# Kernel optimization log

Hardware: AMD Instinct MI355X
Metric: run time of the kernel (lower is better)

## Reference

```python
"""One inference step of a 1-layer hybrid decoder trunk (Hymba-style parallel head groups).

Each layer: RMSNorm -> ONE combined input projection whose columns are split into
  [q (8 heads x 64) | k (2 kv heads x 64) | v (2 x 64) | RG-LRU x-branch (512) | RG-LRU gelu gate branch (512)]
  head group A: sliding-window (128) grouped-query attention with learned per-head sinks and ALiBi,
                computed in banded 128-query blocks (each block reads its own and the previous key block)
  head group B: Griffin recurrent branch: width-4 causal depthwise conv -> RG-LRU (lax.scan) -> * gelu(gate)
  concat [A (512) | B (512)] -> ONE output projection -> residual add
  RMSNorm -> SwiGLU FFN (hidden 2816) -> residual add
final RMSNorm.

Inputs:
  x_prompt   (BATCH, SEQ, D_MODEL)            new sequences, positions 0..SEQ-1
  x_sample   (DEC_BATCH, DEC_SEQ, D_MODEL)    new tokens at positions PAST_LEN..PAST_LEN+DEC_SEQ-1
  cache_k    (DEPTH, DEC_BATCH, WINDOW, N_KV_HEADS, HEAD_DIM)  keys of the last WINDOW past positions (oldest first)
  cache_v    (DEPTH, DEC_BATCH, WINDOW, N_KV_HEADS, HEAD_DIM)  values of the last WINDOW past positions
  state_conv (DEPTH, DEC_BATCH, CONV_W-1, LRU_W)   last 3 conv-input rows of the RG-LRU branch
  state_h    (DEPTH, DEC_BATCH, LRU_W)             RG-LRU hidden state after position PAST_LEN-1
  weights (leading DEPTH axis) and g_final (D_MODEL,)
Outputs (tuple):
  y_prompt        (BATCH, SEQ, D_MODEL)
  y_sample        (DEC_BATCH, DEC_SEQ, D_MODEL)
  new_k_prompt    (DEPTH, BATCH, WINDOW, N_KV_HEADS, HEAD_DIM)
  new_v_prompt    (DEPTH, BATCH, WINDOW, N_KV_HEADS, HEAD_DIM)
  new_conv_prompt (DEPTH, BATCH, CONV_W-1, LRU_W)
  new_h_prompt    (DEPTH, BATCH, LRU_W)
  new_k_sample    (DEPTH, DEC_BATCH, WINDOW, N_KV_HEADS, HEAD_DIM)
  new_v_sample    (DEPTH, DEC_BATCH, WINDOW, N_KV_HEADS, HEAD_DIM)
  new_conv_sample (DEPTH, DEC_BATCH, CONV_W-1, LRU_W)
  new_h_sample    (DEPTH, DEC_BATCH, LRU_W)
"""
import jax, jax.numpy as jnp
from jax import lax

D_MODEL = 1024
BATCH = 4
SEQ = 8192
DEPTH = 1
DEC_BATCH = 128
DEC_SEQ = 4

N_HEADS = 8
N_KV_HEADS = 2
HEAD_DIM = 64
GROUP = N_HEADS // N_KV_HEADS
ATTN_W = N_HEADS * HEAD_DIM
KV_W = N_KV_HEADS * HEAD_DIM
WINDOW = 128
LRU_W = D_MODEL // 2
LRU_BLOCKS = 8
LRU_BW = LRU_W // LRU_BLOCKS
CONV_W = 4
LRU_C = 8.0
MIX_W = ATTN_W + LRU_W
IN_W = ATTN_W + 2 * KV_W + 2 * LRU_W
Q_END = ATTN_W
K_END = Q_END + KV_W
V_END = K_END + KV_W
X_END = V_END + LRU_W
D_FF = -(-8 * D_MODEL // (3 * 256)) * 256
EPS = 1e-6
NEG = -1e30


def _rmsnorm(x, g):
    xf = x.astype(jnp.float32)
    y = xf * lax.rsqrt(jnp.mean(xf * xf, axis=-1, keepdims=True) + EPS) * g.astype(jnp.float32)
    return y.astype(x.dtype)


def _alibi_slopes():
    return jnp.exp2(-8.0 * jnp.arange(1, N_HEADS + 1, dtype=jnp.float32) / N_HEADS)


def _sink_attend(q, kb, vb, dist, sinks):
    s = jnp.einsum('bnqkgd,bnskd->bnkgqs', q, kb).astype(jnp.float32) * (HEAD_DIM ** -0.5)
    slopes = _alibi_slopes().reshape(N_KV_HEADS, GROUP, 1, 1)
    valid = ((dist >= 0) & (dist < WINDOW))[None, :, None, None]
    distf = dist.astype(jnp.float32)[None, :, None, None]
    s = jnp.where(valid, s - slopes * distf, NEG)
    sink = sinks.astype(jnp.float32).reshape(N_KV_HEADS, GROUP, 1, 1)
    m = jnp.maximum(jnp.max(s, axis=-1, keepdims=True), sink)
    p = jnp.exp(s - m)
    p = p / (jnp.sum(p, axis=-1, keepdims=True) + jnp.exp(sink - m))
    out = jnp.einsum('bnkgqs,bnskd->bnqkgd', p.astype(vb.dtype), vb)
    B, n, Tq = out.shape[:3]
    return out.reshape(B, n * Tq, ATTN_W)


def _attn_prompt(q, k, v, sinks):
    B, T = q.shape[:2]
    nb = T // WINDOW
    qb = q.reshape(B, nb, WINDOW, N_KV_HEADS, GROUP, HEAD_DIM)

    def band(t):
        tb = t.reshape(B, nb, WINDOW, N_KV_HEADS, HEAD_DIM)
        prev = jnp.pad(tb[:, :-1], ((0, 0), (1, 0), (0, 0), (0, 0), (0, 0)))
        return jnp.concatenate([prev, tb], axis=2)

    i = jnp.arange(WINDOW)[:, None]
    j = jnp.arange(2 * WINDOW)[None, :]
    d = WINDOW + i - j
    first = (jnp.arange(nb)[:, None, None] == 0) & (j[None] < WINDOW)
    dist = jnp.where(first, -1, d[None])
    out = _sink_attend(qb, band(k), band(v), dist, sinks)
    return out, k[:, -WINDOW:], v[:, -WINDOW:]


def _attn_sample(q, k, v, ck, cv, sinks):
    T = q.shape[1]
    kall = jnp.concatenate([ck.astype(k.dtype), k], axis=1)
    vall = jnp.concatenate([cv.astype(v.dtype), v], axis=1)
    i = jnp.arange(T)[:, None]
    j = jnp.arange(WINDOW + T)[None, :]
    dist = (WINDOW + i - j)[None]
    out = _sink_attend(q[:, None], kall[:, None], vall[:, None], dist, sinks)
    return out, kall[:, -WINDOW:], vall[:, -WINDOW:]


def _causal_conv(x, prefix, w, b):
    T = x.shape[1]
    xp = jnp.concatenate([prefix.astype(x.dtype), x], axis=1)
    out = b + w[0] * xp[:, 0:T]
    for kk in range(1, CONV_W):
        out = out + w[kk] * xp[:, kk:kk + T]
    return out, xp[:, T:]


def _block_diag(x, w, b):
    B, T = x.shape[:2]
    xr = x.reshape(B, T, LRU_BLOCKS, LRU_BW)
    return jnp.einsum('btnd,nde->btne', xr, w).reshape(B, T, LRU_W) + b


def _rg_lru(x, h0, w_a, b_a, w_i, b_i, lam):
    xf = x.astype(jnp.float32)
    r = jax.nn.sigmoid(_block_diag(x, w_a, b_a).astype(jnp.float32))
    ig = jax.nn.sigmoid(_block_diag(x, w_i, b_i).astype(jnp.float32))
    log_a = -LRU_C * r * jax.nn.softplus(-lam.astype(jnp.float32))
    a = jnp.exp(log_a)
    bterm = jnp.sqrt(-jnp.expm1(2.0 * log_a)) * (ig * xf)

    def step(h, ab):
        a_t, b_t = ab
        h = a_t * h + b_t
        return h, h

    h_last, hs = lax.scan(step, h0.astype(jnp.float32), (jnp.swapaxes(a, 0, 1), jnp.swapaxes(bterm, 0, 1)))
    return jnp.swapaxes(hs, 0, 1).astype(x.dtype), h_last


def _layer(x, mode, ck, cv, conv_prefix, h0, g_mix, w_in, b_in, attn_sinks, conv_w, conv_b,
           w_a, b_a, w_i, b_i, lam, w_out, b_out, g_ffn, w_ffn_in, w_ffn_out):
    B, T, _ = x.shape
    u = _rmsnorm(x, g_mix)
    z = u @ w_in + b_in
    q, k, v, xb, yb = jnp.split(z, [Q_END, K_END, V_END, X_END], axis=-1)
    q = q.reshape(B, T, N_KV_HEADS, GROUP, HEAD_DIM)
    k = k.reshape(B, T, N_KV_HEADS, HEAD_DIM)
    v = v.reshape(B, T, N_KV_HEADS, HEAD_DIM)
    if mode == 'prompt':
        attn, nk, nv = _attn_prompt(q, k, v, attn_sinks)
    else:
        attn, nk, nv = _attn_sample(q, k, v, ck, cv, attn_sinks)
    xc, nconv = _causal_conv(xb, conv_prefix, conv_w, conv_b)
    lru, nh = _rg_lru(xc, h0, w_a, b_a, w_i, b_i, lam)
    mix = jnp.concatenate([attn, lru * jax.nn.gelu(yb)], axis=-1)
    h = x + mix @ w_out + b_out
    gate, up = jnp.split(_rmsnorm(h, g_ffn) @ w_ffn_in, [D_FF], axis=-1)
    y = h + (jax.nn.silu(gate) * up) @ w_ffn_out
    return y, nk, nv, nconv, nh


def setup_inputs(seed: int = 0) -> dict:
    key = jax.random.key(seed)
    ks = jax.random.split(key, 23)

    def nrm(k, shape, scale):
        return jax.random.normal(k, shape, jnp.float32) * scale

    u = jax.random.uniform(ks[16], (DEPTH, LRU_W), jnp.float32, minval=0.9, maxval=0.999)
    return {
        'x_prompt': nrm(ks[0], (BATCH, SEQ, D_MODEL), 1.0),
        'x_sample': nrm(ks[1], (DEC_BATCH, DEC_SEQ, D_MODEL), 1.0),
        'cache_k': nrm(ks[2], (DEPTH, DEC_BATCH, WINDOW, N_KV_HEADS, HEAD_DIM), 1.0),
        'cache_v': nrm(ks[3], (DEPTH, DEC_BATCH, WINDOW, N_KV_HEADS, HEAD_DIM), 1.0),
        'state_conv': nrm(ks[4], (DEPTH, DEC_BATCH, CONV_W - 1, LRU_W), 1.0),
        'state_h': nrm(ks[5], (DEPTH, DEC_BATCH, LRU_W), 0.5),
        'g_mix': 1.0 + nrm(ks[6], (DEPTH, D_MODEL), 0.02),
        'w_in': nrm(ks[7], (DEPTH, D_MODEL, IN_W), D_MODEL ** -0.5),
        'b_in': nrm(ks[8], (DEPTH, IN_W), 0.02),
        'attn_sinks': nrm(ks[9], (DEPTH, N_HEADS), 0.5),
        'conv_w': nrm(ks[10], (DEPTH, CONV_W, LRU_W), CONV_W ** -0.5),
        'conv_b': nrm(ks[11], (DEPTH, LRU_W), 0.02),
        'w_a': nrm(ks[12], (DEPTH, LRU_BLOCKS, LRU_BW, LRU_BW), LRU_BW ** -0.5),
        'b_a': nrm(ks[13], (DEPTH, LRU_W), 0.02),
        'w_i': nrm(ks[14], (DEPTH, LRU_BLOCKS, LRU_BW, LRU_BW), LRU_BW ** -0.5),
        'b_i': nrm(ks[15], (DEPTH, LRU_W), 0.02),
        'lam': jnp.log(u) - jnp.log1p(-u),
        'w_out': nrm(ks[17], (DEPTH, MIX_W, D_MODEL), MIX_W ** -0.5),
        'b_out': nrm(ks[18], (DEPTH, D_MODEL), 0.02),
        'g_ffn': 1.0 + nrm(ks[19], (DEPTH, D_MODEL), 0.02),
        'w_ffn_in': nrm(ks[20], (DEPTH, D_MODEL, 2 * D_FF), D_MODEL ** -0.5),
        'w_ffn_out': nrm(ks[21], (DEPTH, D_FF, D_MODEL), D_FF ** -0.5),
        'g_final': 1.0 + nrm(ks[22], (D_MODEL,), 0.02),
    }


def reference(x_prompt, x_sample, cache_k, cache_v, state_conv, state_h, g_mix, w_in, b_in,
              attn_sinks, conv_w, conv_b, w_a, b_a, w_i, b_i, lam, w_out, b_out, g_ffn,
              w_ffn_in, w_ffn_out, g_final):
    yp, ys = x_prompt, x_sample
    pk, pv, pc, ph, sk, sv, sc, sh = [], [], [], [], [], [], [], []
    conv0 = jnp.zeros((x_prompt.shape[0], CONV_W - 1, LRU_W), x_prompt.dtype)
    h_zero = jnp.zeros((x_prompt.shape[0], LRU_W), jnp.float32)
    for l in range(DEPTH):
        lp = (g_mix[l], w_in[l], b_in[l], attn_sinks[l], conv_w[l], conv_b[l], w_a[l], b_a[l],
              w_i[l], b_i[l], lam[l], w_out[l], b_out[l], g_ffn[l], w_ffn_in[l], w_ffn_out[l])
        yp, k1, v1, c1, h1 = _layer(yp, 'prompt', None, None, conv0, h_zero, *lp)
        ys, k2, v2, c2, h2 = _layer(ys, 'sample', cache_k[l], cache_v[l], state_conv[l], state_h[l], *lp)
        pk.append(k1); pv.append(v1); pc.append(c1); ph.append(h1)
        sk.append(k2); sv.append(v2); sc.append(c2); sh.append(h2)
    y_prompt = _rmsnorm(yp, g_final)
    y_sample = _rmsnorm(ys, g_final)
    return (y_prompt, y_sample,
            jnp.stack(pk), jnp.stack(pv), jnp.stack(pc), jnp.stack(ph),
            jnp.stack(sk), jnp.stack(sv), jnp.stack(sc), jnp.stack(sh))
```

## Files before the change

kernel.hip:

```cpp
#include <hip/hip_runtime.h>
#include <hip/hip_cooperative_groups.h>
#include <cstdio>
#include <cstdint>
namespace cg = cooperative_groups;
namespace pg8 {
#define PG8_LAS __attribute__((address_space(3)))
typedef unsigned short bf16_t;
typedef short bf16x8 __attribute__((ext_vector_type(8)));
typedef float f32x4 __attribute__((ext_vector_type(4)));
typedef unsigned u32x4 __attribute__((ext_vector_type(4)));
constexpr int BM = 256, BK = 64, HALF = 128, HTB = HALF * BK * 2  , STAGE_BYTES = 8 * HTB, NXCD = 8, WGM = 8;

__host__ __device__ __forceinline__ int lds_byte(int r, int c) { const int st = (r >> 4) * 2 + (c >> 5), rr = r & 15, cc = c & 31, ob = rr * 64 + cc * 2; return st * 1024 + (ob ^ (((ob >> 9) & 1) << 5)); }
__host__ __device__ __forceinline__ void stage_rc(int b, int& R, int& C) { const int st = b / 1024, sb = b % 1024, swz = sb ^ (((sb >> 9) & 1) << 5); R = (st >> 1) * 16 + swz / 64; C = (st & 1) * 32 + (swz % 64) / 2; }
__host__ __device__ __forceinline__ int perm32(int rho) { const int n = rho >> 4, i = rho & 15; return 8 * (i >> 2) + 4 * n + (i & 3); }

struct Unit { int pm, pn; };
struct Gemm { const bf16_t* A; const bf16_t* Bt; int M, N, K; };

struct StaticOrder {
    int nM, nN, nwg, G, c;
    __host__ __device__ void init(int M, int N, int G_, int c_) { nM = M / BM; nN = N / BM; nwg = nM * nN; G = G_; c = c_; }
    __host__ __device__ bool next(int i, Unit& u) const {
        const long L = (long)i * G + c; if (L >= nwg) return false;
// ... 83 lines not shown
            PG8_LDA(At, 0, 1); PG8_STAGE(PG8_SA(0, 0), a2, voffA);
            PG8_BAR; PG8_WAIT_L(0); PG8_MMA(1, 0, At, B0); PG8_BAR; PG8_SCHED;
            PG8_STAGE(PG8_SB(0, 1), b2 + hstep, voffB);
            PG8_WAIT_V(6); PG8_BAR; PG8_MMA(1, 1, At, B1); PG8_BAR;
            PG8_LDB(B0, 1, 0); PG8_SCHED; PG8_LDA(At, 1, 0); PG8_STAGE(PG8_SA(0, 1), a2 + hstep, voffA);
            PG8_WAIT_L(8); PG8_BAR; PG8_WAIT_L(0); PG8_MMA(0, 0, At, B0); PG8_BAR; PG8_SCHED;
            PG8_LDB(B1, 1, 1); PG8_STAGE(PG8_SB(1, 0), b3, voffB);
            PG8_BAR; PG8_WAIT_L(0); PG8_MMA(0, 1, At, B1); PG8_BAR;
            PG8_LDA(At, 1, 1); PG8_STAGE(PG8_SA(1, 0), a3, voffA);
            PG8_BAR; PG8_WAIT_L(0); PG8_MMA(1, 0, At, B0); PG8_BAR; PG8_SCHED;
            PG8_STAGE(PG8_SB(1, 1), b3 + hstep, voffB);
            PG8_WAIT_V(6); PG8_BAR; PG8_MMA(1, 1, At, B1); PG8_BAR;
            }
        }
        if constexpr (ALIGN_EPI) { if (wr == 0) PG8_BAR; }
        if constexpr (!Epi::AFTER_DRAIN) { E(acc, cur, wr, wc, fr, fq); S.done(cur); }
        if (!has_next) break;
#pragma unroll
        for (int a = 0; a < 2; ++a)
#pragma unroll
            for (int b = 0; b < 2; ++b)
#pragma unroll
                for (int m = 0; m < 4; ++m)
#pragma unroll
                    for (int n = 0; n < 2; ++n) acc[a][b][m][n] = (f32x4){0.f, 0.f, 0.f, 0.f};
        cur = nxt; cA = nA; cB = nB; ++ui;
        if constexpr (ALIGN_EPI) { if (wr == 1) PG8_BAR; }
    }
    PG8_WAIT_V(0);
    if constexpr (!ALIGN_EPI) { if (wr == 0) PG8_BAR; }
    PG8_BAR;
    if constexpr (Epi::AFTER_DRAIN) { E.fused(acc, cur, wr, wc, fr, fq, lds, wid, lane); S.done(cur); }
#undef PG8_SA
#undef PG8_SB
#undef PG8_STAGE
#undef PG8_LDA
#undef PG8_LDB
#undef PG8_MMA
#undef PG8_WAIT_V
#undef PG8_WAIT_L
#undef PG8_BAR
#undef PG8_SCHED
}
}

#define LAS __attribute__((address_space(3)))
typedef unsigned short bf16;
typedef short bf16x8 __attribute__((ext_vector_type(8)));
typedef short s16x4 __attribute__((ext_vector_type(4)));
typedef float f32x4 __attribute__((ext_vector_type(4)));
typedef float f32x16 __attribute__((ext_vector_type(16)));
typedef unsigned u32x4 __attribute__((ext_vector_type(4)));
typedef unsigned u32x2 __attribute__((ext_vector_type(2)));

constexpr int D_MODEL = 1024, NPROMPT = 32768, NSAMPLE = 512, MROWS = NPROMPT + NSAMPLE;
constexpr int SEQ = 8192, IN_W = 1792, D_FF = 2816;
constexpr float EPS = 1e-6f, LOG2E = 1.4426950408889634f, QSCALE = 0.125f * LOG2E;
constexpr size_t O_YP = 0, O_YS = 33554432, O_KP = 34078720, O_VP = 34144256, O_CP = 34209792, O_HP = 34215936, O_KS = 34217984, O_VS = 36315136, O_CS = 38412288, O_HS = 38608896;
constexpr size_t MiB = 1u << 20;
constexpr size_t WS_WIN = 1 * MiB, WS_WOUT = 5 * MiB, WS_WFI = 7 * MiB, WS_WFO = 18 * MiB, WS_WA = 24 * MiB, WS_WI = 24 * MiB + 65536;
constexpr size_t WS_SUMA = 25 * MiB, WS_SUMB = 26 * MiB, WS_SS2 = 27 * MiB, WS_SS3 = 30 * MiB, WS_HB = 33 * MiB;
constexpr size_t WS_XN = 98 * MiB, WS_Q = 163 * MiB, WS_K = 196 * MiB, WS_V = 205 * MiB, WS_XB = 214 * MiB, WS_GY = 247 * MiB, WS_MIX = 280 * MiB, WS_ACT = 98 * MiB, WS_END = 345 * MiB;
constexpr int LDS_BYTES = 147456;

struct Params { const float* in[23]; float* out; unsigned char* ws; int ph_lo, ph_hi; };

__device__ __forceinline__ unsigned pk2(float lo, float hi) {
    typedef __bf16 bf2 __attribute__((ext_vector_type(2)));
    bf2 v; v.x = (__bf16)lo; v.y = (__bf16)hi; return __builtin_bit_cast(unsigned, v);
}
__device__ __forceinline__ unsigned short f2bf(float f) { return (unsigned short)(pk2(f, 0.f) & 0xffffu); }
__device__ __forceinline__ float bf2f(unsigned short b) { return __uint_as_float((unsigned)b << 16); }
__device__ __forceinline__ void store8(bf16* dst, f32x4 a, f32x4 b) {
    u32x4 w; w.x = pk2(a[0], a[1]); w.y = pk2(a[2], a[3]); w.z = pk2(b[0], b[1]); w.w = pk2(b[2], b[3]); *(u32x4*)dst = w;
}
__device__ __forceinline__ float fast_sigmoid(float x) { return __builtin_amdgcn_rcpf(1.0f + __expf(-x)); }
__device__ __forceinline__ float gelu_tanh(float x) { const float u = 0.7978845608028654f * (x + 0.044715f * x * x * x); return x * __builtin_amdgcn_rcpf(1.0f + __expf(-2.0f * u)); }
__device__ __forceinline__ float wave_sum(float v) {
#pragma unroll
    for (int o = 1; o < 64; o <<= 1) v += __shfl_xor(v, o);
    return v;
}
__device__ __forceinline__ float wave_max(float v) {
#pragma unroll
    for (int o = 1; o < 64; o <<= 1) v = fmaxf(v, __shfl_xor(v, o));
    return v;
}

using pg8::Unit;
struct Epi1 {
    static constexpr bool PERM = true, AFTER_DRAIN = false;
    const float* bias; bf16 *Q, *Kb, *Vb, *XB, *GY; float* out;
    __device__ __forceinline__ void operator()(const f32x4 (&acc)[2][2][4][2], const Unit& u, int wr, int wc, int fr, int fq) const {
        const int pn = u.pn;
#pragma unroll
        for (int bj = 0; bj < 2; ++bj) {
            const int gcol = pn * 256 + bj * 128 + wc * 32 + fq * 8;
            const f32x4 b0 = *(const f32x4*)(bias + gcol), b1 = *(const f32x4*)(bias + gcol + 4);
#pragma unroll
            for (int ai = 0; ai < 2; ++ai)
#pragma unroll
                for (int m = 0; m < 4; ++m) {
                    const int row = u.pm * 256 + ai * 128 + wr * 64 + m * 16 + fr;
                    f32x4 v0 = acc[ai][bj][m][0] + b0, v1 = acc[ai][bj][m][1] + b1;
                    if (pn < 2) {
                        store8(Q + (size_t)row * 512 + gcol, v0 * QSCALE, v1 * QSCALE);
                    } else if (pn == 2) {
                        const int c = wc * 32 + fq * 8;
                        store8((bj == 0 ? Kb : Vb) + (size_t)row * 128 + c, v0, v1);
                        float* o = nullptr;
                        if (row < NPROMPT) { const int t = row & 8191; if (t >= 8064) o = out + (bj == 0 ? O_KP : O_VP) + ((size_t)((row >> 13) * 128 + (t - 8064)) * 128 + c); }
                        else { const int r = row - NPROMPT; o = out + (bj == 0 ? O_KS : O_VS) + ((size_t)((r >> 2) * 128 + 124 + (r & 3)) * 128 + c); }
                        if (o) { *(f32x4*)o = v0; *(f32x4*)(o + 4) = v1; }
                    } else if (pn < 5) {
                        const int c = gcol - 768;
                        store8(XB + (size_t)row * 512 + c, v0, v1);
                        float* o = nullptr;
                        if (row < NPROMPT) { const int t = row & 8191; if (t >= 8189) o = out + O_CP + ((size_t)((row >> 13) * 3 + (t - 8189)) * 512 + c); }
                        else { const int r = row - NPROMPT, i = r & 3; if (i >= 1) o = out + O_CS + ((size_t)((r >> 2) * 3 + (i - 1)) * 512 + c); }
                        if (o) { *(f32x4*)o = v0; *(f32x4*)(o + 4) = v1; }
                    } else {
                        const int c = gcol - 1280;
#pragma unroll
                        for (int j = 0; j < 4; ++j) { v0[j] = gelu_tanh(v0[j]); v1[j] = gelu_tanh(v1[j]); }
                        store8(GY + (size_t)row * 512 + c, v0, v1);
                    }
                }
        }
    }
};
struct Epi2 {
    static constexpr bool PERM = false, AFTER_DRAIN = false;
    const float *xp, *xs, *bias; float* out; bf16* Hb; float* SS;
    __device__ __forceinline__ void operator()(const f32x4 (&acc)[2][2][4][2], const Unit& u, int wr, int wc, int fr, int fq) const {
        const int col0 = u.pn * 256 + wc * 32 + 4 * fq;
        f32x4 bv[2][2];
#pragma unroll
        for (int bj = 0; bj < 2; ++bj)
#pragma unroll
            for (int n = 0; n < 2; ++n) bv[bj][n] = *(const f32x4*)(bias + col0 + bj * 128 + n * 16);
#pragma unroll
        for (int ai = 0; ai < 2; ++ai)
#pragma unroll
            for (int m = 0; m < 4; ++m) {
                const int row = u.pm * 256 + ai * 128 + wr * 64 + m * 16 + fr;
                const float* xrow = row < NPROMPT ? xp + (size_t)row * 1024 : xs + (size_t)(row - NPROMPT) * 1024;
                float s = 0.f;
#pragma unroll
                for (int bj = 0; bj < 2; ++bj)
#pragma unroll
                    for (int n = 0; n < 2; ++n) {
                        const int c = col0 + bj * 128 + n * 16;
                        const f32x4 hv = acc[ai][bj][m][n] + bv[bj][n] + *(const f32x4*)(xrow + c);
                        *(f32x4*)(out + (size_t)row * 1024 + c) = hv;
                        u32x2 w; w.x = pk2(hv[0], hv[1]); w.y = pk2(hv[2], hv[3]); *(u32x2*)(Hb + (size_t)row * 1024 + c) = w;
                        s += (hv[0] * hv[0] + hv[1] * hv[1]) + (hv[2] * hv[2] + hv[3] * hv[3]);
                    }
                s += __shfl_xor(s, 16); s += __shfl_xor(s, 32);
                if (fq == 0) SS[(size_t)row * 16 + u.pn * 4 + wc] = s;
            }
    }
};
struct Epi3 {
    static constexpr bool PERM = true, AFTER_DRAIN = false;
    const float* SS; bf16* ACT;
    __device__ __forceinline__ void operator()(const f32x4 (&acc)[2][2][4][2], const Unit& u, int wr, int wc, int fr, int fq) const {
        const int j0 = u.pn * 128 + wc * 32 + fq * 8;
#pragma unroll
        for (int ai = 0; ai < 2; ++ai)
#pragma unroll
            for (int m = 0; m < 4; ++m) {
                const int row = u.pm * 256 + ai * 128 + wr * 64 + m * 16 + fr;
                const f32x4* sp = (const f32x4*)(SS + (size_t)row * 16);
                const f32x4 s0 = sp[0], s1 = sp[1], s2 = sp[2], s3 = sp[3];
                const float ss = ((s0[0] + s0[1]) + (s0[2] + s0[3])) + ((s1[0] + s1[1]) + (s1[2] + s1[3])) + ((s2[0] + s2[1]) + (s2[2] + s2[3])) + ((s3[0] + s3[1]) + (s3[2] + s3[3]));
                const float rstd = __builtin_amdgcn_rsqf(ss * (1.0f / 1024.0f) + EPS);
                f32x4 a[2];
#pragma unroll
                for (int n = 0; n < 2; ++n) {
                    const f32x4 g = acc[ai][0][m][n] * rstd, up = acc[ai][1][m][n] * rstd;
#pragma unroll
                    for (int j = 0; j < 4; ++j) a[n][j] = g[j] * fast_sigmoid(g[j]) * up[j];
                }
                store8(ACT + (size_t)row * D_FF + j0, a[0], a[1]);
            }
    }
};
struct Epi4 {
    static constexpr bool PERM = false, AFTER_DRAIN = false;
    float* out; float* SS;
    __device__ __forceinline__ void operator()(const f32x4 (&acc)[2][2][4][2], const Unit& u, int wr, int wc, int fr, int fq) const {
        const int col0 = u.pn * 256 + wc * 32 + 4 * fq;
#pragma unroll
        for (int ai = 0; ai < 2; ++ai)
#pragma unroll
            for (int m = 0; m < 4; ++m) {
                const int row = u.pm * 256 + ai * 128 + wr * 64 + m * 16 + fr;
                float s = 0.f;
#pragma unroll
                for (int bj = 0; bj < 2; ++bj)
#pragma unroll
                    for (int n = 0; n < 2; ++n) {
                        float* pp = out + (size_t)row * 1024 + col0 + bj * 128 + n * 16;
                        const f32x4 y = *(const f32x4*)pp + acc[ai][bj][m][n];
                        *(f32x4*)pp = y;
                        s += (y[0] * y[0] + y[1] * y[1]) + (y[2] * y[2] + y[3] * y[3]);
                    }
                s += __shfl_xor(s, 16); s += __shfl_xor(s, 32);
                if (fq == 0) SS[(size_t)row * 16 + u.pn * 4 + wc] = s;
            }
    }
};

__device__ __forceinline__ void transpose_item(const float* W, int K, int ldw, bf16* WT, int kb, int dst_n0, int src_n0, const float* g, LAS float* scr, int lane) {
    const int k0 = 64 * kb;
#pragma unroll 8
    for (int i = 0; i < 32; ++i) { const int kk = 2 * i + (lane >> 5); float v = W[(size_t)(k0 + kk) * ldw + src_n0 + (lane & 31)]; if (g) v *= g[k0 + kk]; scr[kk * 33 + (lane & 31)] = v; }
    asm volatile("s_waitcnt lgkmcnt(0)" ::: "memory");
    const int c = lane & 7;
#pragma unroll
    for (int j = 0; j < 4; ++j) { const int n = (lane >> 3) + 8 * j; const LAS float* s = scr + (8 * c) * 33 + n;
        u32x4 o; o.x = pk2(s[0 * 33], s[1 * 33]); o.y = pk2(s[2 * 33], s[3 * 33]); o.z = pk2(s[4 * 33], s[5 * 33]); o.w = pk2(s[6 * 33], s[7 * 33]);
        *(u32x4*)(WT + (size_t)(dst_n0 + n) * K + k0 + 8 * c) = o; }
    asm volatile("s_waitcnt lgkmcnt(0)" ::: "memory");
}
__device__ __forceinline__ void p0_prologue(const Params& p, LAS unsigned char* lds, int tid, int wave, int lane) {
    unsigned char* ws = p.ws;
    LAS float* scr = (LAS float*)(lds + wave * 16384);
    const int gw = blockIdx.x * 8 + wave, NGW = gridDim.x * 8;
    constexpr int I_IN = 16 * 56, I_OUT = 16 * 32, I_FI = 16 * 176, I_FO = 44 * 32, NITEMS = I_IN + I_OUT + I_FI + I_FO;
    for (int it = gw; it < NITEMS; it += NGW) {
        int r = it;
        if (r < I_IN) { const int kb = r / 56, nb = r % 56; transpose_item(p.in[7], 1024, IN_W, (bf16*)(ws + WS_WIN), kb, 32 * nb, 32 * nb, nullptr, scr, lane); continue; } r -= I_IN;
        if (r < I_OUT) { const int kb = r / 32, nb = r % 32; transpose_item(p.in[17], 1024, 1024, (bf16*)(ws + WS_WOUT), kb, 32 * nb, 32 * nb, nullptr, scr, lane); continue; } r -= I_OUT;
        if (r < I_FI) { const int kb = r / 176, nb = r % 176; const int d0 = 32 * nb, pn = d0 >> 8, bj = (d0 >> 7) & 1, i0 = d0 & 127;
            transpose_item(p.in[20], 1024, 2 * D_FF, (bf16*)(ws + WS_WFI), kb, d0, bj * D_FF + 128 * pn + i0, p.in[19], scr, lane); continue; } r -= I_FI;
        { const int kb = r / 32, nb = r % 32; transpose_item(p.in[21], D_FF, 1024, (bf16*)(ws + WS_WFO), kb, 32 * nb, 32 * nb, nullptr, scr, lane); }
    }
    const int gt = blockIdx.x * 512 + tid, NGT = gridDim.x * 512;
    for (int idx = gt; idx < 2 * 32768; idx += NGT) {
        const int which = idx >> 15, r = idx & 32767, n = r >> 12, e = (r >> 6) & 63, d = r & 63;
        const float v = (which ? p.in[14] : p.in[12])[n * 4096 + d * 64 + e];
        ((bf16*)(ws + (which ? WS_WI : WS_WA)))[r] = f2bf(v);
    }
    for (int idx = gt; idx < 2 * 128 * 3968; idx += NGT) {
        const int which = idx / (128 * 3968), r = idx % (128 * 3968), sb = r / 3968, e = r % 3968;
        const f32x4 v = *(const f32x4*)((which ? p.in[3] : p.in[2]) + (size_t)sb * 16384 + 512 + 4 * e);
        *(f32x4*)(p.out + (which ? O_VS : O_KS) + (size_t)sb * 16384 + 4 * e) = v;
    }
    const float* gm = p.in[6];
    f32x4 gv[4];
#pragma unroll
    for (int j = 0; j < 4; ++j) gv[j] = *(const f32x4*)(gm + 256 * j + 4 * lane);
    bf16* XN = (bf16*)(ws + WS_XN);
    for (int row = gw; row < MROWS; row += NGW) {
        const float* xr = row < NPROMPT ? p.in[0] + (size_t)row * 1024 : p.in[1] + (size_t)(row - NPROMPT) * 1024;
        f32x4 v[4]; float s = 0.f;
#pragma unroll
        for (int j = 0; j < 4; ++j) { v[j] = *(const f32x4*)(xr + 256 * j + 4 * lane); s += (v[j][0] * v[j][0] + v[j][1] * v[j][1]) + (v[j][2] * v[j][2] + v[j][3] * v[j][3]); }
        const float rstd = __builtin_amdgcn_rsqf(wave_sum(s) * (1.0f / 1024.0f) + EPS);
#pragma unroll
        for (int j = 0; j < 4; ++j) { const f32x4 o = v[j] * rstd * gv[j]; u32x2 w; w.x = pk2(o[0], o[1]); w.y = pk2(o[2], o[3]); *(u32x2*)(XN + (size_t)row * 1024 + 256 * j + 4 * lane) = w; }
    }
}

__device__ __forceinline__ void attn_prompt_unit(const Params& p, LAS unsigned char* lds, int unit, int tid, int wave, int lane) {
    const int kvh = unit & 1, nb = (unit >> 1) & 63, b = unit >> 7;
    const bf16* Qb = (const bf16*)(p.ws + WS_Q); const bf16* Kb = (const bf16*)(p.ws + WS_K); const bf16* Vb = (const bf16*)(p.ws + WS_V); bf16* MIX = (bf16*)(p.ws + WS_MIX);
    LAS unsigned char* Ks = lds; LAS unsigned char* Vs = lds + 36864;
    const int rowbase = b * SEQ + nb * 128;
#pragma unroll
    for (int i = 0; i < 4; ++i) {
        const int idx = tid + 512 * i, jr = idx >> 3, ck = idx & 7; const int grow = rowbase - 128 + jr;
        u32x4 kv = {0u, 0u, 0u, 0u}, vv = {0u, 0u, 0u, 0u};
        if (nb > 0 || jr >= 128) { kv = *(const u32x4*)(Kb + (size_t)grow * 128 + kvh * 64 + ck * 8); vv = *(const u32x4*)(Vb + (size_t)grow * 128 + kvh * 64 + ck * 8); }
        *(LAS u32x4*)(Ks + jr * 144 + ck * 16) = kv; *(LAS u32x4*)(Vs + jr * 192 + ck * 16) = vv;
    }
    __syncthreads();
    const int g = wave & 3, hh = kvh * 4 + g, c = lane & 31, h = lane >> 5;
    const float slope2 = exp2f(-(float)(hh + 1)) * LOG2E, sink2 = p.in[9][hh] * LOG2E;
#pragma unroll 1
    for (int ci = 0; ci < 2; ++ci) {
        const int r0 = 32 * ((wave >> 2) * 2 + ci);
        bf16x8 qf[4];
#pragma unroll
        for (int s = 0; s < 4; ++s) qf[s] = *(const bf16x8*)(Qb + (size_t)(rowbase + r0 + c) * 512 + hh * 64 + 16 * s + 8 * h);
        f32x16 S[5];
#pragma unroll
        for (int kt = 0; kt < 5; ++kt) {
#pragma unroll
            for (int r = 0; r < 16; ++r) S[kt][r] = 0.f;
#pragma unroll
            for (int s = 0; s < 4; ++s) { const bf16x8 kf = *(const LAS bf16x8*)(Ks + (r0 + 32 * kt + c) * 144 + (16 * s + 8 * h) * 2); S[kt] = __builtin_amdgcn_mfma_f32_32x32x16_bf16(kf, qf[s], S[kt], 0, 0, 0); }
        }
        float m = sink2;
        int base = 128 + c - 4 * h;
        asm volatile("" : "+v"(base));
        const float t0 = -slope2 * (float)base;
#pragma unroll
        for (int kt = 0; kt < 5; ++kt)
#pragma unroll
            for (int r = 0; r < 16; ++r) {
                const int K = 32 * kt + (r & 3) + 8 * (r >> 2);
                float sv = __builtin_fmaf(slope2, (float)K, S[kt][r] + t0);
                if (kt == 0) sv = (base - K < 128) ? sv : -1e30f;
                if (kt == 4) sv = (base - K >= 0) ? sv : -1e30f;
                S[kt][r] = sv;
            }
        if (nb == 0) {
#pragma unroll
            for (int kt = 0; kt < 5; ++kt)
#pragma unroll
                for (int r = 0; r < 16; ++r) { const int K = 32 * kt + (r & 3) + 8 * (r >> 2); if (r0 + 4 * h + K < 128) S[kt][r] = -1e30f; }
        }
#pragma unroll
        for (int kt = 0; kt < 5; ++kt)
#pragma unroll
            for (int r = 0; r < 16; ++r) m = fmaxf(m, S[kt][r]);
        m = fmaxf(m, __shfl_xor(m, 32));
        float l = 0.f;
#pragma unroll
        for (int kt = 0; kt < 5; ++kt)
#pragma unroll
            for (int r = 0; r < 16; ++r) { const float pv = __builtin_amdgcn_exp2f(S[kt][r] - m); S[kt][r] = pv; l += pv; }
        l += __shfl_xor(l, 32); l += __builtin_amdgcn_exp2f(sink2 - m);
        const float inv = 1.0f / l;
        f32x16 O0, O1;
#pragma unroll
        for (int r = 0; r < 16; ++r) { O0[r] = 0.f; O1[r] = 0.f; }
        const int vlane = ((lane & 15) >> 2) * 192 + (16 * ((lane >> 4) & 1) + 4 * (lane & 3)) * 2 + 4 * h * 192;
#pragma unroll
        for (int kt = 0; kt < 5; ++kt)
#pragma unroll
            for (int s = 0; s < 2; ++s) {
                u32x4 pw;
                pw.x = pk2(S[kt][8 * s + 0] * inv, S[kt][8 * s + 1] * inv); pw.y = pk2(S[kt][8 * s + 2] * inv, S[kt][8 * s + 3] * inv);
                pw.z = pk2(S[kt][8 * s + 4] * inv, S[kt][8 * s + 5] * inv); pw.w = pk2(S[kt][8 * s + 6] * inv, S[kt][8 * s + 7] * inv);
                const bf16x8 pa = __builtin_bit_cast(bf16x8, pw);
                const int kb = r0 + 32 * kt + 16 * s;
#pragma unroll
                for (int nt = 0; nt < 2; ++nt) {
                    const s16x4 v0 = __builtin_amdgcn_ds_read_tr16_b64_v4i16((LAS s16x4*)(Vs + kb * 192 + vlane + nt * 64));
                    const s16x4 v1 = __builtin_amdgcn_ds_read_tr16_b64_v4i16((LAS s16x4*)(Vs + (kb + 8) * 192 + vlane + nt * 64));
                    bf16x8 vb; vb[0] = v0[0]; vb[1] = v0[1]; vb[2] = v0[2]; vb[3] = v0[3]; vb[4] = v1[0]; vb[5] = v1[1]; vb[6] = v1[2]; vb[7] = v1[3];
                    if (nt == 0) O0 = __builtin_amdgcn_mfma_f32_32x32x16_bf16(pa, vb, O0, 0, 0, 0); else O1 = __builtin_amdgcn_mfma_f32_32x32x16_bf16(pa, vb, O1, 0, 0, 0);
                }
                asm volatile("" ::: "memory");
            }
#pragma unroll
        for (int r = 0; r < 16; ++r) {
            const int qrow = r0 + (r & 3) + 8 * (r >> 2) + 4 * h;
            bf16* o = MIX + (size_t)(rowbase + qrow) * 1024 + hh * 64 + c;
            o[0] = f2bf(O0[r]); o[32] = f2bf(O1[r]);
        }
    }
    __syncthreads();
}

__device__ __forceinline__ void attn_sample_unit(const Params& p, LAS unsigned char* lds, int unit, int tid, int wave, int lane) {
    const int kvh = unit & 1, sb = unit >> 1;
    const bf16* Qb = (const bf16*)(p.ws + WS_Q); bf16* MIX = (bf16*)(p.ws + WS_MIX);
    LAS float* Kf = (LAS float*)lds; LAS float* Vf = Kf + 132 * 65; LAS float* Qf = Vf + 132 * 64; LAS float* Pf = Qf + 1024;
    for (int i = 0; i < 17; ++i) {
        const int idx = tid + 512 * i;
        if (idx < 132 * 64) {
            const int j = idx >> 6, d = idx & 63; float kv, vv;
// ... 38 lines not shown

template <int MODE>
__device__ __forceinline__ void lru_unit(const Params& p, LAS unsigned char* lds, int unit, int wave, int lane) {
    const int n = wave, cp = lane & 31, th = lane >> 5, c = lane & 31, h = lane >> 5;
    LAS unsigned char* xcs = lds + wave * 9216;
    const bf16* XB = (const bf16*)(p.ws + WS_XB); const bf16* GY = (const bf16*)(p.ws + WS_GY); bf16* MIX = (bf16*)(p.ws + WS_MIX);
    const bf16* WA = (const bf16*)(p.ws + WS_WA); const bf16* WI = (const bf16*)(p.ws + WS_WI);
    float* SUMA = (float*)(p.ws + WS_SUMA); float* SUMB = (float*)(p.ws + WS_SUMB);
    const int b = unit >> 7, chunk = unit & 127;
    const int rowbase = MODE < 2 ? b * SEQ + chunk * 64 : NPROMPT + unit * 32;
    {
        const int ch2 = n * 64 + 2 * cp;
        const float* cw = p.in[10]; const float* cb = p.in[11];
        const float w0a = cw[ch2], w0b = cw[ch2 + 1], w1a = cw[512 + ch2], w1b = cw[512 + ch2 + 1], w2a = cw[1024 + ch2], w2b = cw[1024 + ch2 + 1], w3a = cw[1536 + ch2], w3b = cw[1536 + ch2 + 1];
        const float bia = cb[ch2], bib = cb[ch2 + 1];
        if (MODE < 2) {
            const int tl0 = th * 32;
            float xa[3], xb[3];
#pragma unroll
            for (int i = 0; i < 3; ++i) {
                const int tl = tl0 - 3 + i; unsigned v = 0u;
                if (chunk > 0 || tl >= 0) v = *(const unsigned*)(XB + (size_t)(rowbase + tl) * 512 + ch2);
                xa[i] = bf2f((unsigned short)(v & 0xffffu)); xb[i] = bf2f((unsigned short)(v >> 16));
            }
#pragma unroll
            for (int t = 0; t < 32; ++t) {
                const unsigned v = *(const unsigned*)(XB + (size_t)(rowbase + tl0 + t) * 512 + ch2);
                const float x3a = bf2f((unsigned short)(v & 0xffffu)), x3b = bf2f((unsigned short)(v >> 16));
                const float ya = bia + w0a * xa[0] + w1a * xa[1] + w2a * xa[2] + w3a * x3a, yb = bib + w0b * xb[0] + w1b * xb[1] + w2b * xb[2] + w3b * x3b;
                *(LAS unsigned*)(xcs + (tl0 + t) * 144 + cp * 4) = pk2(ya, yb);
                xa[0] = xa[1]; xa[1] = xa[2]; xa[2] = x3a; xb[0] = xb[1]; xb[1] = xb[2]; xb[2] = x3b;
            }
        } else {
            const float* sc = p.in[4];
#pragma unroll
            for (int q = 0; q < 4; ++q) {
                const int bi = th * 4 + q, sb = unit * 8 + bi;
                float ia[7], ib[7];
#pragma unroll
                for (int i = 0; i < 3; ++i) { ia[i] = sc[(size_t)(sb * 3 + i) * 512 + ch2]; ib[i] = sc[(size_t)(sb * 3 + i) * 512 + ch2 + 1]; }
#pragma unroll
                for (int i = 0; i < 4; ++i) { const unsigned v = *(const unsigned*)(XB + (size_t)(rowbase + bi * 4 + i) * 512 + ch2); ia[3 + i] = bf2f((unsigned short)(v & 0xffffu)); ib[3 + i] = bf2f((unsigned short)(v >> 16)); }
#pragma unroll
                for (int i = 0; i < 4; ++i) {
                    const float ya = bia + w0a * ia[i] + w1a * ia[i + 1] + w2a * ia[i + 2] + w3a * ia[i + 3], yb = bib + w0b * ib[i] + w1b * ib[i + 1] + w2b * ib[i + 2] + w3b * ib[i + 3];
                    *(LAS unsigned*)(xcs + (bi * 4 + i) * 144 + cp * 4) = pk2(ya, yb);
                }
            }
        }
    }
    float hin = 0.f;
    if (MODE == 1) {
        const float* sa = SUMA + (size_t)(b * 128) * 512 + n * 64 + lane; const float* sbp = SUMB + (size_t)(b * 128) * 512 + n * 64 + lane;
        int j = 0;
        for (; j + 8 <= chunk; j += 8) {
            float aa[8], bb[8];
#pragma unroll
            for (int q = 0; q < 8; ++q) { aa[q] = sa[(size_t)(j + q) * 512]; bb[q] = sbp[(size_t)(j + q) * 512]; }
#pragma unroll
            for (int q = 0; q < 8; ++q) hin = aa[q] * hin + bb[q];
        }
        for (; j < chunk; ++j) hin = sa[(size_t)j * 512] * hin + sbp[(size_t)j * 512];
    }
    __syncthreads();
#pragma unroll 1
    for (int et = 0; et < 2; ++et) {
        const int chl = et * 32 + c, ch = n * 64 + chl;
        const float ba = p.in[13][ch], bi_ = p.in[15][ch], lam = p.in[16][ch];
        const float sp8 = 8.0f * log1pf(__expf(-lam));
        bf16x8 wa[4], wi[4];
#pragma unroll
        for (int s = 0; s < 4; ++s) { wa[s] = *(const bf16x8*)(WA + (size_t)(n * 64 + chl) * 64 + 16 * s + 8 * h); wi[s] = *(const bf16x8*)(WI + (size_t)(n * 64 + chl) * 64 + 16 * s + 8 * h); }
        float hcar = MODE == 1 ? __shfl(hin, chl) : 0.f;
        float Atot = 1.f;
#pragma unroll 1
        for (int tt = 0; tt < (MODE == 2 ? 1 : 2); ++tt) {
            f32x16 accA, accI;
#pragma unroll
            for (int r = 0; r < 16; ++r) { accA[r] = 0.f; accI[r] = 0.f; }
#pragma unroll
            for (int s = 0; s < 4; ++s) {
                const bf16x8 af = *(const LAS bf16x8*)(xcs + (tt * 32 + c) * 144 + (16 * s + 8 * h) * 2);
                accA = __builtin_amdgcn_mfma_f32_32x32x16_bf16(af, wa[s], accA, 0, 0, 0);
                accI = __builtin_amdgcn_mfma_f32_32x32x16_bf16(af, wi[s], accI, 0, 0, 0);
            }
            float av[16], bv[16];
#pragma unroll
            for (int r = 0; r < 16; ++r) {
                const int tok = tt * 32 + (r & 3) + 8 * (r >> 2) + 4 * h;
                const float xcv = bf2f(*(const LAS unsigned short*)(xcs + tok * 144 + chl * 2));
                const float rg = fast_sigmoid(accA[r] + ba), ig = fast_sigmoid(accI[r] + bi_);
                const float a = __expf(-sp8 * rg);
                av[r] = a; bv[r] = sqrtf(fmaxf(1.0f - a * a, 0.f)) * ig * xcv;
            }
            if (MODE < 2) {
                float Ae[4], Be[4], Ao[4], Bo[4];
#pragma unroll
                for (int g = 0; g < 4; ++g) {
                    const float A = (av[4 * g] * av[4 * g + 1]) * (av[4 * g + 2] * av[4 * g + 3]);
                    const float B = ((bv[4 * g] * av[4 * g + 1] + bv[4 * g + 1]) * av[4 * g + 2] + bv[4 * g + 2]) * av[4 * g + 3] + bv[4 * g + 3];
                    const float pA = __shfl_xor(A, 32), pB = __shfl_xor(B, 32);
                    Ae[g] = h ? pA : A; Be[g] = h ? pB : B; Ao[g] = h ? A : pA; Bo[g] = h ? B : pB;
                }
                float hs[4]; float x = hcar;
#pragma unroll
                for (int g = 0; g < 4; ++g) { const float he = x; x = Ae[g] * x + Be[g]; const float ho = x; x = Ao[g] * x + Bo[g]; hs[g] = h ? ho : he; Atot *= Ae[g] * Ao[g]; }
                hcar = x;
                if (MODE == 1) {
#pragma unroll
                    for (int g = 0; g < 4; ++g) {
                        float y = hs[g];
#pragma unroll
                        for (int i = 0; i < 4; ++i) {
                            y = av[4 * g + i] * y + bv[4 * g + i];
                            const int row = rowbase + tt * 32 + 8 * g + 4 * h + i;
                            const float gy = bf2f(GY[(size_t)row * 512 + ch]);
                            MIX[(size_t)row * 1024 + 512 + ch] = f2bf(y * gy);
                        }
                    }
                }
            } else {
#pragma unroll
                for (int g = 0; g < 4; ++g) {
                    const int sb = unit * 8 + 2 * g + h;
                    float y = p.in[5][(size_t)sb * 512 + ch];
#pragma unroll
                    for (int i = 0; i < 4; ++i) {
                        y = av[4 * g + i] * y + bv[4 * g + i];
                        const int row = rowbase + 8 * g + 4 * h + i;
                        const float gy = bf2f(GY[(size_t)row * 512 + ch]);
                        MIX[(size_t)row * 1024 + 512 + ch] = f2bf(y * gy);
                    }
                    p.out[O_HS + (size_t)sb * 512 + ch] = y;
                }
            }
        }
        if (MODE == 0 && h == 0) { SUMA[(size_t)(b * 128 + chunk) * 512 + ch] = Atot; SUMB[(size_t)(b * 128 + chunk) * 512 + ch] = hcar; }
        if (MODE == 1 && chunk == 127 && h == 0) p.out[O_HP + (size_t)b * 512 + ch] = hcar;
    }
    __syncthreads();
}

__global__ void __launch_bounds__(512, 2) fwd(Params p) {
    extern __shared__ __attribute__((aligned(16))) unsigned char lds_raw[];
    LAS unsigned char* lds = (LAS unsigned char*)lds_raw;
    const int tid = threadIdx.x, lane = tid & 63, wave = __builtin_amdgcn_readfirstlane(tid >> 6);
    const int lo = p.ph_lo, hi = p.ph_hi, G = gridDim.x;
    unsigned char* ws = p.ws;
#ifdef ONLY_PH
#define IN_PH(k) ((k) == ONLY_PH)
#else
#define IN_PH(k) (lo <= (k) && (k) < hi)
#endif
#define SEAM(k) do { if (lo <= (k) && (k) + 1 < hi) cg::this_grid().sync(); } while (0)

    if (IN_PH(0)) { p0_prologue(p, lds, tid, wave, lane); }
    SEAM(0);
    if (IN_PH(1)) {
        pg8::Gemm g{(const bf16*)(ws + WS_XN), (const bf16*)(ws + WS_WIN), MROWS, IN_W, 1024}; pg8::StaticOrder S; S.init(MROWS, IN_W, G, (int)blockIdx.x);
        Epi1 E{p.in[8], (bf16*)(ws + WS_Q), (bf16*)(ws + WS_K), (bf16*)(ws + WS_V), (bf16*)(ws + WS_XB), (bf16*)(ws + WS_GY), p.out};
        pg8::gemm_phase<Epi1, pg8::StaticOrder, true, true>(lds, g, S, E);
    }
    SEAM(1);
    if (IN_PH(2)) {
        for (int u = blockIdx.x; u < 1280; u += G) {
            if (u < 512) attn_prompt_unit(p, lds, u, tid, wave, lane);
            else if (u < 1024) lru_unit<0>(p, lds, u - 512, wave, lane);
            else attn_sample_unit(p, lds, u - 1024, tid, wave, lane);
        }
    }
    SEAM(2);
    if (IN_PH(3)) {
        for (int u = blockIdx.x; u < 528; u += G) {
            if (u < 512) lru_unit<1>(p, lds, u, wave, lane);
            else lru_unit<2>(p, lds, u - 512, wave, lane);
        }
    }
    SEAM(3);
    if (IN_PH(4)) {
        pg8::Gemm g{(const bf16*)(ws + WS_MIX), (const bf16*)(ws + WS_WOUT), MROWS, 1024, 1024}; pg8::StaticOrder S; S.init(MROWS, 1024, G, (int)blockIdx.x);
        Epi2 E{p.in[0], p.in[1], p.in[18], p.out, (bf16*)(ws + WS_HB), (float*)(ws + WS_SS2)};
        pg8::gemm_phase<Epi2, pg8::StaticOrder, true, true>(lds, g, S, E);
    }
    SEAM(4);
    if (IN_PH(5)) {
        pg8::Gemm g{(const bf16*)(ws + WS_HB), (const bf16*)(ws + WS_WFI), MROWS, 2 * D_FF, 1024}; pg8::StaticOrder S; S.init(MROWS, 2 * D_FF, G, (int)blockIdx.x);
        Epi3 E{(const float*)(ws + WS_SS2), (bf16*)(ws + WS_ACT)};
        pg8::gemm_phase<Epi3, pg8::StaticOrder, true, true>(lds, g, S, E);
    }
    SEAM(5);
    if (IN_PH(6)) {
        pg8::Gemm g{(const bf16*)(ws + WS_ACT), (const bf16*)(ws + WS_WFO), MROWS, 1024, D_FF}; pg8::StaticOrder S; S.init(MROWS, 1024, G, (int)blockIdx.x);
        Epi4 E{p.out, (float*)(ws + WS_SS3)};
        pg8::gemm_phase<Epi4, pg8::StaticOrder, true, true>(lds, g, S, E);
    }
    SEAM(6);
    if (IN_PH(7)) {
        const float* gf = p.in[22]; const float* SS = (const float*)(ws + WS_SS3);
        f32x4 gv[4];
#pragma unroll
        for (int j = 0; j < 4; ++j) gv[j] = *(const f32x4*)(gf + 256 * j + 4 * lane);
        for (int row = blockIdx.x * 8 + wave; row < MROWS; row += G * 8) {
            const f32x4* sp = (const f32x4*)(SS + (size_t)row * 16);
            const f32x4 s0 = sp[0], s1 = sp[1], s2 = sp[2], s3 = sp[3];
            const float ss = ((s0[0] + s0[1]) + (s0[2] + s0[3])) + ((s1[0] + s1[1]) + (s1[2] + s1[3])) + ((s2[0] + s2[1]) + (s2[2] + s2[3])) + ((s3[0] + s3[1]) + (s3[2] + s3[3]));
            const float rstd = __builtin_amdgcn_rsqf(ss * (1.0f / 1024.0f) + EPS);
            float* yr = p.out + (size_t)row * 1024;
#pragma unroll
            for (int j = 0; j < 4; ++j) { f32x4* q = (f32x4*)(yr + 256 * j + 4 * lane); *q = *q * rstd * gv[j]; }
        }
    }
}

#ifndef N_LAUNCH_MODE
#define N_LAUNCH_MODE 1
#endif
extern "C" void kernel_launch(void* const* d_in, const int* in_sizes, int n_in, void* d_out, int out_size, void* d_ws, size_t ws_size, hipStream_t stream) {
    static int grid = 0;
    if (!grid) {
        if (n_in != 23 || ws_size < WS_END) { fprintf(stderr, "kernel_launch: unexpected n_in %d / ws_size %zu\n", n_in, ws_size); return; }
        int dev = 0, cus = 0, per_cu = 0;
        hipGetDevice(&dev); hipDeviceGetAttribute(&cus, hipDeviceAttributeMultiprocessorCount, dev);
        hipFuncSetAttribute((const void*)fwd, hipFuncAttributeMaxDynamicSharedMemorySize, LDS_BYTES);
        hipOccupancyMaxActiveBlocksPerMultiprocessor(&per_cu, fwd, 512, LDS_BYTES);
        if (per_cu < 1) { fprintf(stderr, "kernel_launch: occupancy query says %d blocks per CU\n", per_cu); per_cu = 1; }
        grid = cus;
    }
    Params p{};
    for (int i = 0; i < 23; ++i) p.in[i] = (const float*)d_in[i];
    p.out = (float*)d_out; p.ws = (unsigned char*)d_ws;
    if (N_LAUNCH_MODE == 1) {
        p.ph_lo = 0; p.ph_hi = 8;
        void* args[] = {&p};
        hipError_t e = hipLaunchCooperativeKernel((const void*)fwd, dim3(grid), dim3(512), args, LDS_BYTES, stream);
        if (e != hipSuccess) fprintf(stderr, "cooperative launch failed: %s (grid %d)\n", hipGetErrorString(e), grid);
    } else {
        for (int ph = 0; ph < 8; ++ph) { p.ph_lo = ph; p.ph_hi = ph + 1; hipLaunchKernelGGL(fwd, dim3(grid), dim3(512), LDS_BYTES, stream, p); }
    }
}
```

Measured before the change: 1.359 ms.

## Read residual from bf16 copy in FFN-out epilogue; split phase-2 unit loops

Result: faster. 1.300 ms (-4.3%).

```diff
diff --git a/kernel.hip b/kernel.hip
--- a/kernel.hip
+++ b/kernel.hip
@@ -259,7 +259,6 @@
                     for (int n = 0; n < 2; ++n) {
                         const int c = col0 + bj * 128 + n * 16;
                         const f32x4 hv = acc[ai][bj][m][n] + bv[bj][n] + *(const f32x4*)(xrow + c);
-                        *(f32x4*)(out + (size_t)row * 1024 + c) = hv;
                         u32x2 w; w.x = pk2(hv[0], hv[1]); w.y = pk2(hv[2], hv[3]); *(u32x2*)(Hb + (size_t)row * 1024 + c) = w;
                         s += (hv[0] * hv[0] + hv[1] * hv[1]) + (hv[2] * hv[2] + hv[3] * hv[3]);
                     }
@@ -295,7 +294,7 @@
 };
 struct Epi4 {
     static constexpr bool PERM = false, AFTER_DRAIN = false;
-    float* out; float* SS;
+    float* out; const bf16* Hb; float* SS;
     __device__ __forceinline__ void operator()(const f32x4 (&acc)[2][2][4][2], const Unit& u, int wr, int wc, int fr, int fq) const {
         const int col0 = u.pn * 256 + wc * 32 + 4 * fq;
 #pragma unroll
@@ -308,9 +307,11 @@
                 for (int bj = 0; bj < 2; ++bj)
 #pragma unroll
                     for (int n = 0; n < 2; ++n) {
-                        float* pp = out + (size_t)row * 1024 + col0 + bj * 128 + n * 16;
-                        const f32x4 y = *(const f32x4*)pp + acc[ai][bj][m][n];
-                        *(f32x4*)pp = y;
+                        const size_t off = (size_t)row * 1024 + col0 + bj * 128 + n * 16;
+                        const u32x2 hw = *(const u32x2*)(Hb + off);
+                        f32x4 y; y[0] = __uint_as_float(hw.x << 16); y[1] = __uint_as_float(hw.x & 0xffff0000u); y[2] = __uint_as_float(hw.y << 16); y[3] = __uint_as_float(hw.y & 0xffff0000u);
+                        y += acc[ai][bj][m][n];
+                        *(f32x4*)(out + off) = y;
                         s += (y[0] * y[0] + y[1] * y[1]) + (y[2] * y[2] + y[3] * y[3]);
                     }
                 s += __shfl_xor(s, 16); s += __shfl_xor(s, 32);
@@ -319,6 +320,16 @@
     }
 };
 
+#ifndef DUP_PH
+#define DUP_PH -1
+#endif
+template <bool DUP> struct ProbeOrder : pg8::StaticOrder {
+    __device__ bool next(int i, Unit& u) const {
+        if (!DUP) return pg8::StaticOrder::next(i, u);
+        const int R = c < nwg ? (nwg - c + G - 1) / G : 0;
+        return i < 2 * R && pg8::StaticOrder::next(i < R ? i : i - R, u);
+    }
+};
 __device__ __forceinline__ void transpose_item(const float* W, int K, int ldw, bf16* WT, int kb, int dst_n0, int src_n0, const float* g, LAS float* scr, int lane) {
     const int k0 = 64 * kb;
 #pragma unroll 8
@@ -663,47 +674,49 @@
 #else
 #define IN_PH(k) (lo <= (k) && (k) < hi)
 #endif
+#define REPS(k)
 #define SEAM(k) do { if (lo <= (k) && (k) + 1 < hi) cg::this_grid().sync(); } while (0)
 
-    if (IN_PH(0)) { p0_prologue(p, lds, tid, wave, lane); }
+    if (IN_PH(0)) { p0_prologue(p, lds, tid, wave, lane); if (DUP_PH == 0) p0_prologue(p, lds, tid, wave, lane); }
     SEAM(0);
-    if (IN_PH(1)) {
-        pg8::Gemm g{(const bf16*)(ws + WS_XN), (const bf16*)(ws + WS_WIN), MROWS, IN_W, 1024}; pg8::StaticOrder S; S.init(MROWS, IN_W, G, (int)blockIdx.x);
+    if (IN_PH(1)) REPS(1) {
+        pg8::Gemm g{(const bf16*)(ws + WS_XN), (const bf16*)(ws + WS_WIN), MROWS, IN_W, 1024}; ProbeOrder<DUP_PH == 1> S; S.init(MROWS, IN_W, G, (int)blockIdx.x);
         Epi1 E{p.in[8], (bf16*)(ws + WS_Q), (bf16*)(ws + WS_K), (bf16*)(ws + WS_V), (bf16*)(ws + WS_XB), (bf16*)(ws + WS_GY), p.out};
-        pg8::gemm_phase<Epi1, pg8::StaticOrder, true, true>(lds, g, S, E);
+        pg8::gemm_phase<Epi1, ProbeOrder<DUP_PH == 1>, true, true>(lds, g, S, E);
     }
     SEAM(1);
     if (IN_PH(2)) {
-        for (int u = blockIdx.x; u < 1280; u += G) {
-            if (u < 512) attn_prompt_unit(p, lds, u, tid, wave, lane);
-            else if (u < 1024) lru_unit<0>(p, lds, u - 512, wave, lane);
-            else attn_sample_unit(p, lds, u - 1024, tid, wave, lane);
-        }
+#pragma unroll 1
+        for (int u = blockIdx.x; u < (DUP_PH == 20 ? 1024 : 512); u += G) attn_prompt_unit(p, lds, u & 511, tid, wave, lane);
+#pragma unroll 1
+        for (int u = blockIdx.x; u < (DUP_PH == 21 ? 1024 : 512); u += G) lru_unit<0>(p, lds, u & 511, wave, lane);
+#pragma unroll 1
+        for (int u = blockIdx.x; u < (DUP_PH == 22 ? 512 : 256); u += G) attn_sample_unit(p, lds, u & 255, tid, wave, lane);
     }
     SEAM(2);
-    if (IN_PH(3)) {
-        for (int u = blockIdx.x; u < 528; u += G) {
-            if (u < 512) lru_unit<1>(p, lds, u, wave, lane);
-            else lru_unit<2>(p, lds, u - 512, wave, lane);
-        }
+    if (IN_PH(3)) REPS(3) {
+#pragma unroll 1
+        for (int u = blockIdx.x; u < (DUP_PH == 3 ? 1024 : 512); u += G) lru_unit<1>(p, lds, u & 511, wave, lane);
+#pragma unroll 1
+        for (int u = blockIdx.x; u < 16; u += G) lru_unit<2>(p, lds, u, wave, lane);
     }
     SEAM(3);
-    if (IN_PH(4)) {
-        pg8::Gemm g{(const bf16*)(ws + WS_MIX), (const bf16*)(ws + WS_WOUT), MROWS, 1024, 1024}; pg8::StaticOrder S; S.init(MROWS, 1024, G, (int)blockIdx.x);
+    if (IN_PH(4)) REPS(4) {
+        pg8::Gemm g{(const bf16*)(ws + WS_MIX), (const bf16*)(ws + WS_WOUT), MROWS, 1024, 1024}; ProbeOrder<DUP_PH == 4> S; S.init(MROWS, 1024, G, (int)blockIdx.x);
         Epi2 E{p.in[0], p.in[1], p.in[18], p.out, (bf16*)(ws + WS_HB), (float*)(ws + WS_SS2)};
-        pg8::gemm_phase<Epi2, pg8::StaticOrder, true, true>(lds, g, S, E);
+        pg8::gemm_phase<Epi2, ProbeOrder<DUP_PH == 4>, true, true>(lds, g, S, E);
     }
     SEAM(4);
-    if (IN_PH(5)) {
-        pg8::Gemm g{(const bf16*)(ws + WS_HB), (const bf16*)(ws + WS_WFI), MROWS, 2 * D_FF, 1024}; pg8::StaticOrder S; S.init(MROWS, 2 * D_FF, G, (int)blockIdx.x);
+    if (IN_PH(5)) REPS(5) {
+        pg8::Gemm g{(const bf16*)(ws + WS_HB), (const bf16*)(ws + WS_WFI), MROWS, 2 * D_FF, 1024}; ProbeOrder<DUP_PH == 5> S; S.init(MROWS, 2 * D_FF, G, (int)blockIdx.x);
         Epi3 E{(const float*)(ws + WS_SS2), (bf16*)(ws + WS_ACT)};
-        pg8::gemm_phase<Epi3, pg8::StaticOrder, true, true>(lds, g, S, E);
+        pg8::gemm_phase<Epi3, ProbeOrder<DUP_PH == 5>, true, true>(lds, g, S, E);
     }
     SEAM(5);
     if (IN_PH(6)) {
-        pg8::Gemm g{(const bf16*)(ws + WS_ACT), (const bf16*)(ws + WS_WFO), MROWS, 1024, D_FF}; pg8::StaticOrder S; S.init(MROWS, 1024, G, (int)blockIdx.x);
-        Epi4 E{p.out, (float*)(ws + WS_SS3)};
-        pg8::gemm_phase<Epi4, pg8::StaticOrder, true, true>(lds, g, S, E);
+        pg8::Gemm g{(const bf16*)(ws + WS_ACT), (const bf16*)(ws + WS_WFO), MROWS, 1024, D_FF}; ProbeOrder<DUP_PH == 6> S; S.init(MROWS, 1024, G, (int)blockIdx.x);
+        Epi4 E{p.out, (const bf16*)(ws + WS_HB), (float*)(ws + WS_SS3)};
+        pg8::gemm_phase<Epi4, ProbeOrder<DUP_PH == 6>, true, true>(lds, g, S, E);
     }
     SEAM(6);
     if (IN_PH(7)) {
```
